# Performance work log

Measured on AMD Instinct MI355X. Metric: run time of the kernel, lower is better.

## Reference

```python
"""Hybrid bidirectional encoder block (Hymba-style parallel head groups).

Each layer: sandwich RMSNorm around (a) a token-mixing sub-layer whose single combined
input projection is partitioned into a Hyena order-2 group (bidirectional implicit long
convolution via FFT between short-conv gates) and a differential-attention group (rotary
q/k, two softmax maps per head, learned lambda), concatenated into one output projection;
and (b) a dense squared-ReLU MLP.

Inputs: x (BATCH, SEQ, D_MODEL) float32 plus per-layer parameters stacked on a leading DEPTH axis.
Output: (BATCH, SEQ, D_MODEL).
"""
import math
import jax
import jax.numpy as jnp
from jax import lax

D_MODEL = 1024
BATCH = 8
SEQ = 4096
DEPTH = 1

HYENA_WIDTH = D_MODEL // 2
ATTN_WIDTH = D_MODEL - HYENA_WIDTH
ATTN_HEAD_DIM = 64
ATTN_HEADS = ATTN_WIDTH // (2 * ATTN_HEAD_DIM)
IN_WIDTH = 3 * HYENA_WIDTH + 3 * ATTN_WIDTH
FILTER_EMB_DIM = 33
FILTER_ORDER = 64
FILTER_TARGET = 1e-2
FILTER_FAST_DECAY_PCT = 0.3
FILTER_SLOW_DECAY_PCT = 1.5
D_FF = 4 * D_MODEL
ROPE_THETA = 10000.0
Q_BLOCK = 128
NORM_EPS = 1e-6
SUBLN_EPS = 1e-5


F32 = jnp.float32


def rms_norm(x, gain, eps=NORM_EPS):
    xf = x.astype(F32)
    y = xf * lax.rsqrt(jnp.mean(xf * xf, axis=-1, keepdims=True) + eps)
    return (y * gain.astype(F32)).astype(x.dtype)


def short_conv_centred(u, w, b):
    L = u.shape[1]
    up = jnp.pad(u, ((0, 0), (1, 1), (0, 0)))
    return up[:, 0:L] * w[0] + up[:, 1:L + 1] * w[1] + up[:, 2:L + 2] * w[2] + b


def hyena_positional_features(L):
    bands = (FILTER_EMB_DIM - 1) // 2
    t = jnp.linspace(0.0, 1.0, L, dtype=F32)[:, None]
    w = (2.0 * math.pi / L) * jnp.arange(L, dtype=F32)[:, None]
    f = jnp.linspace(1e-4, bands - 1, bands, dtype=F32)[None, :]
    fw = f * w
    return jnp.concatenate([t, jnp.cos(fw), -jnp.sin(fw)], axis=-1)


def hyena_decay_window(L):
    t = jnp.linspace(0.0, 1.0, L, dtype=F32)[:, None]
    max_decay = math.log(FILTER_TARGET) / FILTER_FAST_DECAY_PCT
    min_decay = math.log(FILTER_TARGET) / FILTER_SLOW_DECAY_PCT
    deltas = jnp.linspace(min_decay, max_decay, HYENA_WIDTH, dtype=F32)[None, :]
    return jnp.exp(-t * jnp.abs(deltas))


def implicit_filters(z, decay, w1, b1, w2, b2, w3, b3, w4, freq):
    freq = freq.astype(F32)
    h = jnp.sin(freq * (z @ w1.astype(F32) + b1.astype(F32)))
    h = jnp.sin(freq * (h @ w2.astype(F32) + b2.astype(F32)))
    h = jnp.sin(freq * (h @ w3.astype(F32) + b3.astype(F32)))
    h = (h @ w4.astype(F32)).reshape(z.shape[0], 2, HYENA_WIDTH)
    h = h * decay[:, None, :]
    return h[:, 0], h[:, 1]


def fft_conv(u, h):
    L = u.shape[1]
    n = 2 * L
    uf = jnp.fft.rfft(u, n=n, axis=1)
    hf = jnp.fft.rfft(h, n=n, axis=0)
    return jnp.fft.irfft(uf * hf[None], n=n, axis=1)[:, :L]


def bidirectional_long_conv(u, h_fwd, h_bwd, bias):
    u32 = u.astype(F32)
    y_fwd = fft_conv(u32, h_fwd)
    y_bwd = jnp.flip(fft_conv(jnp.flip(u32, axis=1), h_bwd), axis=1)
    return y_fwd + y_bwd + u32 * bias.astype(F32)


def hyena_mixer(u, conv_w, conv_b, h_fwd, h_bwd, filt_bias):
    u = short_conv_centred(u, conv_w, conv_b)
    x0, x1, v = jnp.split(u, 3, axis=-1)
    y = bidirectional_long_conv(v * x1, h_fwd, h_bwd, filt_bias)
    return (y * x0.astype(F32)).astype(u.dtype)


def rope_tables(L):
    inv = ROPE_THETA ** (-jnp.arange(0, ATTN_HEAD_DIM, 2, dtype=F32) / ATTN_HEAD_DIM)
    ang = jnp.arange(L, dtype=F32)[:, None] * inv[None, :]
    ang = jnp.concatenate([ang, ang], axis=-1)
    return jnp.cos(ang), jnp.sin(ang)


def apply_rope(x, cos, sin):
    x = x.astype(F32)
    x1, x2 = jnp.split(x, 2, axis=-1)
    rot = jnp.concatenate([-x2, x1], axis=-1)
    return x * cos[None, :, None, None, :] + rot * sin[None, :, None, None, :]


def differential_attention(q, k, v, lam):
    B, S = q.shape[0], q.shape[1]
    nb = S // Q_BLOCK
    qb = q.reshape(B, nb, Q_BLOCK, ATTN_HEADS, 2, ATTN_HEAD_DIM).transpose(1, 0, 3, 4, 2, 5)
    kt = k.transpose(0, 2, 3, 1, 4)
    vt = v.astype(F32).transpose(0, 2, 1, 3)

    def block(q_blk):
        s = jnp.einsum('bhcqd,bhcsd->bhcqs', q_blk, kt)
        p = jax.nn.softmax(s, axis=-1)
        w = p[:, :, 0] - lam * p[:, :, 1]
        return jnp.einsum('bhqs,bhse->bhqe', w, vt)

    o = lax.map(block, qb)
    return o.transpose(1, 0, 3, 2, 4).reshape(B, S, ATTN_HEADS, 2 * ATTN_HEAD_DIM)


def setup_inputs(seed: int = 0) -> dict:
    key = jax.random.key(seed)
    ks = jax.random.split(key, 32)

    def nrm(k, shape, std):
        return std * jax.random.normal(k, shape, F32)

    def gain(k, n):
        return 1.0 + nrm(k, (DEPTH, n), 0.01)

    return {
        'x': jax.random.normal(ks[0], (BATCH, SEQ, D_MODEL), F32),
        'attn_pre_gain': gain(ks[1], D_MODEL),
        'attn_post_gain': gain(ks[2], D_MODEL),
        'w_in': nrm(ks[3], (DEPTH, D_MODEL, IN_WIDTH), D_MODEL ** -0.5),
        'conv_w': nrm(ks[4], (DEPTH, 3, 3 * HYENA_WIDTH), 3 ** -0.5),
        'conv_b': nrm(ks[5], (DEPTH, 3 * HYENA_WIDTH), 0.02),
        'filt_w1': nrm(ks[6], (DEPTH, FILTER_EMB_DIM, FILTER_ORDER), FILTER_EMB_DIM ** -0.5),
        'filt_b1': nrm(ks[7], (DEPTH, FILTER_ORDER), 0.1),
        'filt_w2': nrm(ks[8], (DEPTH, FILTER_ORDER, FILTER_ORDER), FILTER_ORDER ** -0.5),
        'filt_b2': nrm(ks[9], (DEPTH, FILTER_ORDER), 0.1),
        'filt_w3': nrm(ks[10], (DEPTH, FILTER_ORDER, FILTER_ORDER), FILTER_ORDER ** -0.5),
        'filt_b3': nrm(ks[11], (DEPTH, FILTER_ORDER), 0.1),
        'filt_w4': nrm(ks[12], (DEPTH, FILTER_ORDER, 2 * HYENA_WIDTH), 0.02),
        'filt_freq': 1.0 + nrm(ks[13], (DEPTH, FILTER_ORDER), 0.01),
        'filt_bias': nrm(ks[14], (DEPTH, HYENA_WIDTH), 1.0),
        'lam_q1': nrm(ks[15], (DEPTH, ATTN_HEAD_DIM), 0.1),
        'lam_k1': nrm(ks[16], (DEPTH, ATTN_HEAD_DIM), 0.1),
        'lam_q2': nrm(ks[17], (DEPTH, ATTN_HEAD_DIM), 0.1),
        'lam_k2': nrm(ks[18], (DEPTH, ATTN_HEAD_DIM), 0.1),
        'subln_gain': gain(ks[19], 2 * ATTN_HEAD_DIM),
        'w_out': nrm(ks[20], (DEPTH, HYENA_WIDTH + ATTN_WIDTH, D_MODEL), (HYENA_WIDTH + ATTN_WIDTH) ** -0.5),
        'mlp_pre_gain': gain(ks[21], D_MODEL),
        'mlp_post_gain': gain(ks[22], D_MODEL),
        'w_up': nrm(ks[23], (DEPTH, D_MODEL, D_FF), D_MODEL ** -0.5),
        'w_down': nrm(ks[24], (DEPTH, D_FF, D_MODEL), D_FF ** -0.5),
    }


def reference(x, attn_pre_gain, attn_post_gain, w_in, conv_w, conv_b, filt_w1, filt_b1, filt_w2, filt_b2,
              filt_w3, filt_b3, filt_w4, filt_freq, filt_bias, lam_q1, lam_k1, lam_q2, lam_k2, subln_gain,
              w_out, mlp_pre_gain, mlp_post_gain, w_up, w_down):
    B, S, _ = x.shape
    z = hyena_positional_features(S)
    decay = hyena_decay_window(S)
    cos, sin = rope_tables(S)
    scale = ATTN_HEAD_DIM ** -0.5
    for l in range(DEPTH):
        h = rms_norm(x, attn_pre_gain[l])
        proj = h @ w_in[l]
        u_hy = proj[..., :3 * HYENA_WIDTH]
        q, k, v = jnp.split(proj[..., 3 * HYENA_WIDTH:], 3, axis=-1)

        h_fwd, h_bwd = implicit_filters(z, decay, filt_w1[l], filt_b1[l], filt_w2[l], filt_b2[l],
                                        filt_w3[l], filt_b3[l], filt_w4[l], filt_freq[l])
        y_hy = hyena_mixer(u_hy, conv_w[l], conv_b[l], h_fwd, h_bwd, filt_bias[l])

        q = apply_rope(q.reshape(B, S, ATTN_HEADS, 2, ATTN_HEAD_DIM), cos, sin) * scale
        k = apply_rope(k.reshape(B, S, ATTN_HEADS, 2, ATTN_HEAD_DIM), cos, sin)
        v = v.reshape(B, S, ATTN_HEADS, 2 * ATTN_HEAD_DIM)
        lam_init = 0.8 - 0.6 * math.exp(-0.3 * l)
        lam = (jnp.exp(jnp.sum(lam_q1[l].astype(F32) * lam_k1[l].astype(F32)))
               - jnp.exp(jnp.sum(lam_q2[l].astype(F32) * lam_k2[l].astype(F32))) + lam_init)
        o = differential_attention(q, k, v, lam)
        o = rms_norm(o, subln_gain[l], SUBLN_EPS) * (1.0 - lam_init)
        y_attn = o.reshape(B, S, ATTN_WIDTH).astype(x.dtype)

        mix = jnp.concatenate([y_hy, y_attn], axis=-1) @ w_out[l]
        x = x + rms_norm(mix, attn_post_gain[l])

        h = rms_norm(x, mlp_pre_gain[l])
        y = jnp.square(jax.nn.relu(h @ w_up[l])) @ w_down[l]
        x = x + rms_norm(y, mlp_post_gain[l])
    return x
```

## Files before the change

### kernel.hip

```cpp
#include <hip/hip_runtime.h>
#include <hip/hip_cooperative_groups.h>
#include <cstdio>
#include <cstdint>
#include <cmath>
namespace cg = cooperative_groups;
#ifndef MK_COOP
#define MK_COOP 1
#endif
namespace pg8 {
#define PG8_LAS __attribute__((address_space(3)))
typedef unsigned short bf16_t;
typedef short bf16x8 __attribute__((ext_vector_type(8)));
typedef float f32x4 __attribute__((ext_vector_type(4)));
typedef unsigned u32x4 __attribute__((ext_vector_type(4)));
constexpr int BM = 256, BK = 64, HALF = 128, HTB = HALF * BK * 2  , STAGE_BYTES = 8 * HTB, NXCD = 8, WGM = 8;

__host__ __device__ __forceinline__ int lds_byte(int r, int c) { const int st = (r >> 4) * 2 + (c >> 5), rr = r & 15, cc = c & 31, ob = rr * 64 + cc * 2; return st * 1024 + (ob ^ (((ob >> 9) & 1) << 5)); }
__host__ __device__ __forceinline__ void stage_rc(int b, int& R, int& C) { const int st = b / 1024, sb = b % 1024, swz = sb ^ (((sb >> 9) & 1) << 5); R = (st >> 1) * 16 + swz / 64; C = (st & 1) * 32 + (swz % 64) / 2; }
__host__ __device__ __forceinline__ int perm32(int rho) { const int n = rho >> 4, i = rho & 15; return 8 * (i >> 2) + 4 * n + (i & 3); }

struct Unit { int pm, pn; };
struct Gemm { const bf16_t* A; const bf16_t* Bt; int M, N, K; };

struct StaticOrder {
// ... 53 lines not shown
                    for (int j = 0; j < 4; ++j) { ol[j] = (lo[j] * c[j] - hi[j] * s[j]) * sc; oh[j] = (hi[j] * c[j] + lo[j] * s[j]) * sc; }
                    u32x4 w; w.x = cvt_pk_bf16(ol[0], ol[1]); w.y = cvt_pk_bf16(ol[2], ol[3]); w.z = cvt_pk_bf16(oh[0], oh[1]); w.w = cvt_pk_bf16(oh[2], oh[3]);
                    *(u32x4*)(rowp + ((u.pn < 2) ? bj * HALF : bj * (64 * 8192))) = w; } }
    }
};
struct EpiUV {
    static constexpr bool PERM = true, AFTER_DRAIN = false;
    bf16_t* UT; bf16_t* VT;
    __device__ __forceinline__ void operator()(const f32x4 (&acc)[2][2][4][2], const Unit& u, int wr, int wc, int fr, int fq) const {
        const int row0 = u.pm * BM + wr * 64 + fr; const int col0 = u.pn * BM + wc * 32 + 8 * fq;
#pragma unroll
        for (int ai = 0; ai < 2; ++ai)
#pragma unroll
            for (int m = 0; m < 4; ++m) { const int row = row0 + ai * HALF + m * 16;
#pragma unroll
                for (int bj = 0; bj < 2; ++bj) { const int col = col0 + bj * HALF; bf16_t* p;
                    if (u.pm < 6) p = UT + (size_t)row * 32768 + col;
                    else { const int ev = row - 1536, hh = ev >> 7, ee = ev & 127, bb = col >> 12, pos = col & 4095;
                        p = VT + ((size_t)((bb * 4 + hh) * 64 + (pos >> 6)) * 8192 + ee * 64 + (pos & 48) + ((pos & 8) >> 1)); }
                    const f32x4 v0 = acc[ai][bj][m][0], v1 = acc[ai][bj][m][1];
                    u32x4 w; w.x = cvt_pk_bf16(v0[0], v0[1]); w.y = cvt_pk_bf16(v0[2], v0[3]); w.z = cvt_pk_bf16(v1[0], v1[1]); w.w = cvt_pk_bf16(v1[2], v1[3]);
                    if (u.pm < 6) *(u32x4*)p = w;
                    else { *(u32x2*)p = (u32x2){w.x, w.y}; *(u32x2*)(p + 8) = (u32x2){w.z, w.w}; } } }
    }
};
template <class Epi, class Sched, bool ALIGN_EPI = false, bool SP2 = false>
__device__ __forceinline__ void gemm_phase(PG8_LAS unsigned char* lds, const Gemm g, const Sched& S, const Epi& E) {
    const int tid = threadIdx.x, wid = __builtin_amdgcn_readfirstlane(tid >> 6), lane = tid & 63, wr = wid >> 2, wc = wid & 3, fr = lane & 15, fq = lane >> 4;
    const int K = g.K, nt = K / BK;
    unsigned voffA[2], voffB[2];
#pragma unroll
    for (int i = 0; i < 2; ++i) { int R, C; stage_rc(tid * 16 + i * 8192, R, C); const int Rb = Epi::PERM ? ((R & ~31) + perm32(R & 31)) : R;
        voffA[i] = (unsigned)(R * K + C) * 2u; voffB[i] = (unsigned)(Rb * K + C) * 2u; }
    const size_t kstep = (size_t)(BK * 2);
    const size_t hstep = (size_t)HALF * K * 2;
    const size_t tstep = 2 * hstep;
    const unsigned ldsw = (unsigned)wid * 1024u;
    const int aoff = lds_byte(wr * 64 + fr, fq * 8), boff = lds_byte(wc * 32 + fr, fq * 8);
#define PG8_SA(b, h) (((b) * 2 + (h)) * HTB)
#define PG8_SB(b, h) ((4 + (b) * 2 + (h)) * HTB)
#define PG8_STAGE(bufoff, gbase, voff) do { _Pragma("unroll") for (int _i = 0; _i < 2; ++_i) \
        __builtin_amdgcn_global_load_lds((const unsigned*)((const char*)(gbase) + (voff)[_i]), (PG8_LAS unsigned*)(lds + (bufoff) + ldsw + _i * 8192), 16, 0, 0); } while (0)
#define PG8_LDA(dst, b, h) do { _Pragma("unroll") for (int m = 0; m < 4; ++m) _Pragma("unroll") for (int k = 0; k < 2; ++k) dst[m][k] = *(const PG8_LAS bf16x8*)(lds + PG8_SA(b, h) + aoff + m * 2048 + k * 1024); } while (0)
#define PG8_LDB(dst, b, h) do { _Pragma("unroll") for (int n = 0; n < 2; ++n) _Pragma("unroll") for (int k = 0; k < 2; ++k) dst[n][k] = *(const PG8_LAS bf16x8*)(lds + PG8_SB(b, h) + boff + n * 2048 + k * 1024); } while (0)
#define PG8_MMA(ai, bj, At, Bt) do { __builtin_amdgcn_s_setprio(1); _Pragma("unroll") for (int m = 0; m < 4; ++m) _Pragma("unroll") for (int n = 0; n < 2; ++n) _Pragma("unroll") for (int k = 0; k < 2; ++k) \
        acc[ai][bj][m][n] = __builtin_amdgcn_mfma_f32_16x16x32_bf16(Bt[n][k], At[m][k], acc[ai][bj][m][n], 0, 0, 0); __builtin_amdgcn_s_setprio(0); } while (0)
// ... 85 lines not shown
    if constexpr (Epi::AFTER_DRAIN) { E.fused(acc, cur, wr, wc, fr, fq, lds, wid, lane); S.done(cur); }
#undef PG8_SA
#undef PG8_SB
#undef PG8_STAGE
#undef PG8_LDA
#undef PG8_LDB
#undef PG8_MMA
#undef PG8_WAIT_V
#undef PG8_WAIT_L
#undef PG8_BAR
#undef PG8_SCHED
}
}

constexpr int BATCH = 8, SEQ = 4096, DM = 1024, MTOK = BATCH * SEQ, HYW = 512, NIN = 3072, DFF = 4096;
constexpr int NWAVES = 8, NTHR = 512;
constexpr float NORM_EPS = 1e-6f, SUBLN_EPS = 1e-5f;
constexpr float QSCALE = 0.125f * 1.4426950408889634f;
constexpr int HRLEN = 8224;
constexpr size_t MiB = 1u << 20;
constexpr size_t WS_WIN = 0, WS_WOUT = 6 * MiB, WS_WUP = 8 * MiB, WS_WDOWN = 16 * MiB;
constexpr size_t WS_HR = 24 * MiB;
constexpr size_t WS_ROPE = 33 * MiB;
constexpr size_t WS_CTL = 34 * MiB, CTL_BYTES = 16384;
constexpr size_t WS_XN = 40 * MiB;
constexpr size_t WS_MO = 104 * MiB;
constexpr size_t WS_YT = 168 * MiB;
constexpr size_t WS_UVT = 200 * MiB;
constexpr size_t WS_QK = 328 * MiB;
constexpr size_t WS_KT = 360 * MiB;
constexpr size_t WS_VT = 296 * MiB;
constexpr size_t WS_MIX = 392 * MiB;
constexpr size_t WS_H = 200 * MiB;
constexpr size_t WS_END = 456 * MiB;
constexpr int LDS_BYTES = 135168;

#define LAS __attribute__((address_space(3)))
typedef unsigned short bf16;
typedef unsigned u32x4 __attribute__((ext_vector_type(4)));
typedef unsigned u32x2 __attribute__((ext_vector_type(2)));
typedef float f32x4 __attribute__((ext_vector_type(4)));
typedef float f32x16 __attribute__((ext_vector_type(16)));
typedef short bf16x8 __attribute__((ext_vector_type(8)));
typedef short s16x4 __attribute__((ext_vector_type(4)));

__device__ __forceinline__ unsigned f2bf(float f) { unsigned u = __builtin_bit_cast(unsigned, f); return (u + 0x7fffu + ((u >> 16) & 1u)) >> 16; }
__device__ __forceinline__ unsigned pk2(float lo, float hi) { return f2bf(lo) | (f2bf(hi) << 16); }
// ... 29 lines not shown
    const int c = lane & 7;
#pragma unroll
    for (int j = 0; j < 4; ++j) { const int n = (lane >> 3) + 8 * j; const LAS float* s = scr + (8 * c) * 33 + n;
        u32x4 o; o.x = pk2(s[0 * 33], s[1 * 33]); o.y = pk2(s[2 * 33], s[3 * 33]); o.z = pk2(s[4 * 33], s[5 * 33]); o.w = pk2(s[6 * 33], s[7 * 33]);
        *(u32x4*)(WT + (size_t)(n0 + n) * K + k0 + 8 * c) = o; }
    LDS_WAIT(); asm volatile("" ::: "memory");
}
__device__ __forceinline__ void rms_row_to_bf16(const float* xrow, const float* gain, bf16* orow, int lane) {
    const f32x4* xr = (const f32x4*)xrow + lane; const f32x4* gr = (const f32x4*)gain + lane;
    f32x4 v[4]; float s = 0.f;
#pragma unroll
    for (int j = 0; j < 4; ++j) { v[j] = xr[64 * j]; s += (v[j].x * v[j].x + v[j].y * v[j].y) + (v[j].z * v[j].z + v[j].w * v[j].w); }
    const float r = 1.0f / sqrtf(wave_sum(s) * (1.f / DM) + NORM_EPS);
    unsigned long long* o8 = (unsigned long long*)orow + lane;
#pragma unroll
    for (int j = 0; j < 4; ++j) { const f32x4 g = gr[64 * j];
        o8[64 * j] = (unsigned long long)pk2(v[j].x * r * g.x, v[j].y * r * g.y) | ((unsigned long long)pk2(v[j].z * r * g.z, v[j].w * r * g.w) << 32); }
}

__device__ __forceinline__ void filter_item(LAS unsigned char* lds, const Args& a, bf16* HR, int pg, int tid) {
    LAS float* Z = (LAS float*)lds;
    LAS float* HA = Z + 16 * 33;
    LAS float* HB = HA + 16 * 64;
    const float* w1 = a.in[6]; const float* b1 = a.in[7]; const float* w2 = a.in[8]; const float* b2 = a.in[9];
    const float* w3 = a.in[10]; const float* b3 = a.in[11]; const float* w4 = a.in[12]; const float* freq = a.in[13]; const float* fbias = a.in[14];
    const int t0 = 16 * pg;
    for (int i = tid; i < 16 * 33; i += NTHR) { const int p = i / 33, f = i % 33; const int pos = t0 + p; float val;
        if (f == 0) val = (float)pos * (1.0f / (float)(SEQ - 1));
        else { const int j = (f - 1) & 15; const float fj = 1e-4f + (float)j * ((15.0f - 1e-4f) / 15.0f); const float w = (6.283185307179586f / (float)SEQ) * (float)pos; const float arg = fj * w;
            val = (f <= 16) ? cosf(arg) : -sinf(arg); }
        Z[i] = val; }
    __syncthreads();
    for (int o = tid; o < 1024; o += NTHR) { const int p = o >> 6, n = o & 63; float acc = b1[n];
#pragma unroll 3
        for (int f = 0; f < 33; ++f) acc += Z[p * 33 + f] * w1[f * 64 + n];
        HA[o] = sinf(freq[n] * acc); }
    __syncthreads();
    for (int o = tid; o < 1024; o += NTHR) { const int p = o >> 6, n = o & 63; float acc = b2[n];
#pragma unroll 4
        for (int f = 0; f < 64; ++f) acc += HA[p * 64 + f] * w2[f * 64 + n];
        HB[o] = sinf(freq[n] * acc); }
    __syncthreads();
    for (int o = tid; o < 1024; o += NTHR) { const int p = o >> 6, n = o & 63; float acc = b3[n];
#pragma unroll 4
        for (int f = 0; f < 64; ++f) acc += HB[p * 64 + f] * w3[f * 64 + n];
        HA[o] = sinf(freq[n] * acc); }
    __syncthreads();
    {   const int c = tid;
        float af[16], ab[16];
#pragma unroll
        for (int p = 0; p < 16; ++p) { af[p] = 0.f; ab[p] = 0.f; }
#pragma unroll 2
        for (int k = 0; k < 64; ++k) { const float wf = w4[k * 1024 + c], wb = w4[k * 1024 + 512 + c];
#pragma unroll
            for (int p = 0; p < 16; ++p) { const float hv = HA[p * 64 + k]; af[p] += hv * wf; ab[p] += hv * wb; } }
        const float min_decay = -4.605170185988091f / 1.5f, max_decay = -4.605170185988091f / 0.3f;
        const float adelta = fabsf(min_decay + (float)c * ((max_decay - min_decay) / 511.0f));
        bf16* hr = HR + (size_t)c * HRLEN;
#pragma unroll
        for (int p = 0; p < 16; ++p) { const int pos = t0 + p; const float tl = (float)pos * (1.0f / (float)(SEQ - 1)); const float dec = expf(-tl * adelta);
            const float vf = af[p] * dec, vb = ab[p] * dec;
            if (pos == 0) hr[4096] = (bf16)f2bf(vf + vb + fbias[c]);
            else { hr[4096 - pos] = (bf16)f2bf(vf); hr[4096 + pos] = (bf16)f2bf(vb); } }
        if (pg == 0) { hr[0] = 0; for (int i = 8192; i < HRLEN; ++i) hr[i] = 0; }
    }
    __syncthreads();
}

namespace att {
constexpr int KP = 272, VP = 144, KBUF = 64 * KP, VBUF = 128 * VP, VOFF = 2 * KBUF;
constexpr int NT = SEQ / 64;
__device__ __forceinline__ float max3(float a, float b, float c) { return fmaxf(fmaxf(a, b), c); }
__device__ __forceinline__ float fadd_s(float a, float b) { float r; asm("v_add_f32_e32 %0, %1, %2" : "=v"(r) : "v"(a), "v"(b)); return r; }
#define SBAR() __builtin_amdgcn_sched_barrier(0)
__device__ __forceinline__ void v_load(bf16x8 (&vf)[4], const LAS unsigned char* vb, int ks) {
#pragma unroll
    for (int e = 0; e < 4; ++e) vf[e] = *(const LAS bf16x8*)(vb + e * 32 * VP + ks * 32);
}
__device__ __forceinline__ void pv_tile(f32x16 (&o)[4], const u32x4 (&P)[4], bf16x8 (&vf0)[4], const LAS unsigned char* vb) {
    bf16x8 vf1[4];
#pragma unroll
    for (int ks = 0; ks < 4; ++ks) { const bf16x8 pb = __builtin_bit_cast(bf16x8, P[ks]);
        if (ks == 0 || ks == 2) v_load(vf1, vb, ks + 1); else if (ks == 1) v_load(vf0, vb, 2);
        SBAR(); __builtin_amdgcn_s_setprio(1);
#pragma unroll
        for (int e = 0; e < 4; ++e) o[e] = __builtin_amdgcn_mfma_f32_32x32x16_bf16((ks & 1) ? vf1[e] : vf0[e], pb, o[e], 0, 0, 0);
        __builtin_amdgcn_s_setprio(0); SBAR(); }
}
__device__ __forceinline__ float xhalf_max(float v) { auto rr = __builtin_amdgcn_permlane32_swap(__float_as_uint(v), __float_as_uint(v), false, false); return fmaxf(__uint_as_float(rr[0]), __uint_as_float(rr[1])); }
__device__ __forceinline__ float xhalf_sum(float v) { auto rr = __builtin_amdgcn_permlane32_swap(__float_as_uint(v), __float_as_uint(v), false, false); return __uint_as_float(rr[0]) + __uint_as_float(rr[1]); }
constexpr int QOFF = 2 * KBUF + 3 * VBUF;
#define ATT_SLOT(T, PKW, PVW, PKL, PVL) do { const int t = (T); \
        const LAS unsigned char* kst = lds + (t & 1) * KBUF; \
        bf16x8 vf0[4]; \
        if (c == 1 && t > 0) { v_load(vf0, lds + VOFF + vprev + voff, 0); pv_tile(o, P, vf0, lds + VOFF + vprev + voff); } \
        if (t + 1 < NT && VAR != 4) { _Pragma("unroll") for (int i = 0; i < 2; ++i) { PKL[i] = *(const u32x4*)(gk[i] + (size_t)(t + 1) * 8192); PVL[i] = *(const u32x4*)(gv[i] + (size_t)(t + 1) * 8192); } } \
        SBAR(); \
        f32x16 s0, s1; \
        { const LAS unsigned char* kb = kst + r32 * KP + c * 128 + hi * 16; const LAS unsigned char* qb_ = lds + QOFF + wid * 4096 + lane * 16; \
          bf16x8 ka[4], kc2[4], qa[2], qc[2]; \
          qa[0] = *(const LAS bf16x8*)(qb_); qa[1] = *(const LAS bf16x8*)(qb_ + 1024); \
          ka[0] = *(const LAS bf16x8*)(kb); ka[1] = *(const LAS bf16x8*)(kb + 32 * KP); ka[2] = *(const LAS bf16x8*)(kb + 32); ka[3] = *(const LAS bf16x8*)(kb + 32 * KP + 32); \
          SBAR(); \
          qc[0] = *(const LAS bf16x8*)(qb_ + 2048); qc[1] = *(const LAS bf16x8*)(qb_ + 3072); \
          kc2[0] = *(const LAS bf16x8*)(kb + 64); kc2[1] = *(const LAS bf16x8*)(kb + 32 * KP + 64); kc2[2] = *(const LAS bf16x8*)(kb + 96); kc2[3] = *(const LAS bf16x8*)(kb + 32 * KP + 96); \
          __builtin_amdgcn_s_setprio(1); s0 = __builtin_amdgcn_mfma_f32_32x32x16_bf16(ka[0], qa[0], zero16, 0, 0, 0); s1 = __builtin_amdgcn_mfma_f32_32x32x16_bf16(ka[1], qa[0], zero16, 0, 0, 0); \
          s0 = __builtin_amdgcn_mfma_f32_32x32x16_bf16(ka[2], qa[1], s0, 0, 0, 0); s1 = __builtin_amdgcn_mfma_f32_32x32x16_bf16(ka[3], qa[1], s1, 0, 0, 0); \
          SBAR(); \
          s0 = __builtin_amdgcn_mfma_f32_32x32x16_bf16(kc2[0], qc[0], s0, 0, 0, 0); s1 = __builtin_amdgcn_mfma_f32_32x32x16_bf16(kc2[1], qc[0], s1, 0, 0, 0); \
          s0 = __builtin_amdgcn_mfma_f32_32x32x16_bf16(kc2[2], qc[1], s0, 0, 0, 0); s1 = __builtin_amdgcn_mfma_f32_32x32x16_bf16(kc2[3], qc[1], s1, 0, 0, 0); __builtin_amdgcn_s_setprio(0); } \
        if (c == 0) v_load(vf0, lds + VOFF + vcur + voff, 0); \
        SBAR(); \
        float mx = max3(s0[0], s1[0], s0[1]); \
        mx = max3(mx, s1[1], s0[2]); mx = max3(mx, s1[2], s0[3]); mx = max3(mx, s1[3], s0[4]); mx = max3(mx, s1[4], s0[5]); \
        mx = max3(mx, s1[5], s0[6]); mx = max3(mx, s1[6], s0[7]); mx = max3(mx, s1[7], s0[8]); mx = max3(mx, s1[8], s0[9]); \
        mx = max3(mx, s1[9], s0[10]); mx = max3(mx, s1[10], s0[11]); mx = max3(mx, s1[11], s0[12]); mx = max3(mx, s1[12], s0[13]); \
        mx = max3(mx, s1[13], s0[14]); mx = max3(mx, s1[14], s0[15]); mx = fmaxf(mx, s1[15]); \
        mx = xhalf_max(mx); \
        if (t == 0) { if (__any(fabsf(mx) > 8.0f)) { mref = mx; gen = true; } } \
        else if (__any(mx > mref + 8.0f)) { const float mnew = fmaxf(mx, mref); const float al = __builtin_amdgcn_exp2f(mref - mnew); \
            _Pragma("unroll") for (int e = 0; e < 4; ++e) _Pragma("unroll") for (int r = 0; r < 16; ++r) o[e][r] *= al; \
            lsum *= al; mref = mnew; gen = true; } \
        float ps0 = 0.f, ps1 = 0.f; \
        if (gen) { _Pragma("unroll") for (int r = 0; r < 16; ++r) { s0[r] = __builtin_amdgcn_exp2f(s0[r] - mref); s1[r] = __builtin_amdgcn_exp2f(s1[r] - mref); ps0 += s0[r]; ps0 += s1[r]; } } \
        else { _Pragma("unroll") for (int r = 0; r < 16; ++r) { s0[r] = __builtin_amdgcn_exp2f(s0[r]); s1[r] = __builtin_amdgcn_exp2f(s1[r]); ps0 += s0[r]; ps0 += s1[r]; } } \
        lsum += ps0 + ps1; \
        P[0] = (u32x4){cvtpk(s0[0], s0[1]), cvtpk(s0[2], s0[3]), cvtpk(s0[4], s0[5]), cvtpk(s0[6], s0[7])}; \
        P[1] = (u32x4){cvtpk(s0[8], s0[9]), cvtpk(s0[10], s0[11]), cvtpk(s0[12], s0[13]), cvtpk(s0[14], s0[15])}; \
        P[2] = (u32x4){cvtpk(s1[0], s1[1]), cvtpk(s1[2], s1[3]), cvtpk(s1[4], s1[5]), cvtpk(s1[6], s1[7])}; \
        P[3] = (u32x4){cvtpk(s1[8], s1[9]), cvtpk(s1[10], s1[11]), cvtpk(s1[12], s1[13]), cvtpk(s1[14], s1[15])}; \
        if (c == 0) pv_tile(o, P, vf0, lds + VOFF + vcur + voff); \
        if (t + 1 < NT && VAR != 4) { LAS unsigned char* kn = lds + ((t + 1) & 1) * KBUF; LAS unsigned char* vn = lds + vnext; \
            _Pragma("unroll") for (int i = 0; i < 2; ++i) { *(LAS u32x4*)(kn + lk[i]) = PKW[i]; *(LAS u32x4*)(vn + lv[i]) = PVW[i]; } } \
        { const int tmp = vprev; vprev = vcur; vcur = vnext; vnext = tmp; } \
        if (VAR != 3) __syncthreads(); \
    } while (0)
template <int VAR> __device__ __forceinline__ void unit(LAS unsigned char* lds, const bf16* QK, const bf16* KT, const bf16* VT, bf16* MIX, const float* sgain, float lam, int b, int h, int qb) {
    const int tid = threadIdx.x, lane = tid & 63, r32 = lane & 31, hi = lane >> 5; const int wid = __builtin_amdgcn_readfirstlane(tid >> 6);
    const int qsub = wid & 3, c = wid >> 2;
    const size_t rowbase = (size_t)b * SEQ; const int q0 = qb * 128 + qsub * 32;
    { const bf16* qp = QK + (rowbase + q0 + r32) * 512 + h * 128 + c * 64 + hi * 8;
#pragma unroll
      for (int ds = 0; ds < 4; ++ds) *(LAS bf16x8*)(lds + QOFF + wid * 4096 + ds * 1024 + lane * 16) = *(const bf16x8*)(qp + ds * 16); }
    const bf16* gk[2]; const bf16* gv[2]; int lk[2], lv[2];
#pragma unroll
    for (int i = 0; i < 2; ++i) { const int id = tid + NTHR * i; const int kr = id >> 4, kc = id & 15; const int ve = id >> 3, vc = id & 7;
        gk[i] = KT + (size_t)(b * 4 + h) * 64 * 8192 + id * 8; lk[i] = kr * KP + kc * 16;
        gv[i] = VT + (size_t)(b * 4 + h) * 64 * 8192 + id * 8; lv[i] = VOFF + ve * VP + vc * 16; }
    u32x4 pkA[2], pvA[2];
#pragma unroll
    for (int i = 0; i < 2; ++i) { pkA[i] = *(const u32x4*)gk[i]; pvA[i] = *(const u32x4*)gv[i]; }
#pragma unroll
    for (int i = 0; i < 2; ++i) { *(LAS u32x4*)(lds + lk[i]) = pkA[i]; *(LAS u32x4*)(lds + lv[i]) = pvA[i]; }
    __syncthreads();
    f32x16 o[4];
#pragma unroll
    for (int e = 0; e < 4; ++e) o[e] = (f32x16){};
    const f32x16 zero16 = (f32x16){};
    float mref = 0.f, lsum = 0.f; bool gen = false;
    u32x4 P[4];
#pragma unroll
    for (int ks = 0; ks < 4; ++ks) P[ks] = (u32x4){0u, 0u, 0u, 0u};
    int vcur = 0, vprev = 2 * VBUF, vnext = VBUF;
    const int voff = r32 * VP + hi * 16;
    for (int tt = 0; tt < NT; ++tt) {
        ATT_SLOT(tt, pkA, pvA, pkA, pvA);
    }
    if (c == 1) { bf16x8 vf0[4]; v_load(vf0, lds + VOFF + vprev + voff, 0); pv_tile(o, P, vf0, lds + VOFF + vprev + voff); }
    __syncthreads();
    lsum = xhalf_sum(lsum);
    const float sc = (c == 0) ? (1.0f / lsum) : (lam / lsum);
    LAS float* X = (LAS float*)lds + qsub * (128 * 32);
    if (c == 1) {
#pragma unroll
        for (int e = 0; e < 4; ++e)
#pragma unroll
            for (int r = 0; r < 16; ++r) { const int ee = 32 * e + (r & 3) + 8 * (r >> 2) + 4 * hi; X[ee * 32 + r32] = o[e][r] * sc; } }
    __syncthreads();
    if (c == 0) { float ss = 0.f;
#pragma unroll
        for (int e = 0; e < 4; ++e)
#pragma unroll
            for (int r = 0; r < 16; ++r) { const int ee = 32 * e + (r & 3) + 8 * (r >> 2) + 4 * hi; const float v = o[e][r] * sc - X[ee * 32 + r32]; o[e][r] = v; ss += v * v; }
        ss = xhalf_sum(ss);
        const float rs = (1.0f / sqrtf(ss * (1.0f / 128.0f) + SUBLN_EPS)) * 0.8f;
        bf16* op = MIX + (rowbase + q0 + r32) * 1024 + 512 + h * 128;
#pragma unroll
        for (int e = 0; e < 4; ++e)
#pragma unroll
// ... 241 lines not shown
    }
    SEAM(2);
#ifndef DUP_P3
#define DUP_P3 1
#endif
    if (IN(3)) for (int rep3 = 0; rep3 < DUP_P3; ++rep3) {
        LAS unsigned short* scr = (LAS unsigned short*)(lds + wave * 16384);
        for (int it = gw; it < 8 * (MTOK / 64); it += NGW) { const int ct = it & 7, mt = it >> 3; const int c0 = 64 * ct, m0 = 64 * mt;
#pragma unroll
            for (int i = 0; i < 8; ++i) { const int cc = 8 * i + (lane >> 3), mch = lane & 7; const u32x4 v = *(const u32x4*)(YT + (size_t)(c0 + cc) * MTOK + m0 + 8 * mch);
                LAS unsigned* d = (LAS unsigned*)(scr + cc * 66 + 8 * mch); d[0] = v.x; d[1] = v.y; d[2] = v.z; d[3] = v.w; }
            LDS_WAIT(); asm volatile("" ::: "memory");
#pragma unroll
            for (int i = 0; i < 8; ++i) { const int mm = 8 * i + (lane >> 3), cch = lane & 7; const LAS unsigned short* s = scr + (8 * cch) * 66 + mm;
                u32x4 o; o.x = (unsigned)s[0] | ((unsigned)s[66] << 16); o.y = (unsigned)s[2 * 66] | ((unsigned)s[3 * 66] << 16);
                o.z = (unsigned)s[4 * 66] | ((unsigned)s[5 * 66] << 16); o.w = (unsigned)s[6 * 66] | ((unsigned)s[7 * 66] << 16);
                *(u32x4*)(MIX + (size_t)(m0 + mm) * 1024 + c0 + 8 * cch) = o; }
            LDS_WAIT(); asm volatile("" ::: "memory"); }
        __syncthreads();
    }
    SEAM(3);
    if (IN(4)) {
        pg8::Gemm g{MIX, Wout_t, MTOK, DM, DM}; pg8::StaticOrder S; S.init(MTOK, DM, G, bx);
        pg8::EpiBf16<0> E{MO, DM};
        pg8::gemm_phase<pg8::EpiBf16<0>, pg8::StaticOrder, true, true>(lds, g, S, E);
    }
    SEAM(4);
#ifndef DUP_P5
#define DUP_P5 1
#endif
    if (IN(5)) for (int rep5 = 0; rep5 < DUP_P5; ++rep5) {
        const f32x4* gp = (const f32x4*)a.in[2] + lane; const f32x4* gm = (const f32x4*)a.in[21] + lane;
        for (int m = gw; m < MTOK; m += NGW) {
            const f32x4* xr = (const f32x4*)(x + (size_t)m * DM) + lane; const u32x2* mr = (const u32x2*)(MO + (size_t)m * DM) + lane;
            f32x4 v[4], y[4]; float s = 0.f;
#pragma unroll
            for (int j = 0; j < 4; ++j) { v[j] = xr[64 * j]; const u32x2 w = mr[64 * j]; y[j] = (f32x4){bflo(w.x), bfhi(w.x), bflo(w.y), bfhi(w.y)};
                s += (y[j].x * y[j].x + y[j].y * y[j].y) + (y[j].z * y[j].z + y[j].w * y[j].w); }
            const float r = 1.0f / sqrtf(wave_sum(s) * (1.f / DM) + NORM_EPS); float s2 = 0.f;
            f32x4* orow = (f32x4*)(a.out + (size_t)m * DM) + lane;
#pragma unroll
            for (int j = 0; j < 4; ++j) { const f32x4 g = gp[64 * j]; v[j] = v[j] + y[j] * r * g; orow[64 * j] = v[j];
                s2 += (v[j].x * v[j].x + v[j].y * v[j].y) + (v[j].z * v[j].z + v[j].w * v[j].w); }
            const float r2 = 1.0f / sqrtf(wave_sum(s2) * (1.f / DM) + NORM_EPS);
            unsigned long long* o8 = (unsigned long long*)(XN + (size_t)m * DM) + lane;
#pragma unroll
            for (int j = 0; j < 4; ++j) { const f32x4 g = gm[64 * j];
                o8[64 * j] = (unsigned long long)pk2(v[j].x * r2 * g.x, v[j].y * r2 * g.y) | ((unsigned long long)pk2(v[j].z * r2 * g.z, v[j].w * r2 * g.w) << 32); }
        }
    }
    SEAM(5);
#ifndef DUP_P6
#define DUP_P6 1
#endif
    if (IN(6)) for (int rep6 = 0; rep6 < DUP_P6; ++rep6) {
        pg8::Gemm g{XN, Wup_t, MTOK, DFF, DM}; pg8::StaticOrder S; S.init(MTOK, DFF, G, bx);
        pg8::EpiBf16<1> E{HB, DFF};
        pg8::gemm_phase<pg8::EpiBf16<1>, pg8::StaticOrder, true, true>(lds, g, S, E);
    }
    SEAM(6);
    if (IN(7)) {
        pg8::Gemm g{HB, Wdown_t, MTOK, DM, DFF}; pg8::StaticOrder S; S.init(MTOK, DM, G, bx);
        pg8::EpiBf16<0> E{MO, DM};
        pg8::gemm_phase<pg8::EpiBf16<0>, pg8::StaticOrder, true, true>(lds, g, S, E);
    }
    SEAM(7);
    if (IN(8)) {
        const f32x4* gp = (const f32x4*)a.in[22] + lane;
        for (int m = gw; m < MTOK; m += NGW) {
            f32x4* orow = (f32x4*)(a.out + (size_t)m * DM) + lane; const u32x2* mr = (const u32x2*)(MO + (size_t)m * DM) + lane;
            f32x4 v[4], y[4]; float s = 0.f;
#pragma unroll
            for (int j = 0; j < 4; ++j) { v[j] = orow[64 * j]; const u32x2 w = mr[64 * j]; y[j] = (f32x4){bflo(w.x), bfhi(w.x), bflo(w.y), bfhi(w.y)};
                s += (y[j].x * y[j].x + y[j].y * y[j].y) + (y[j].z * y[j].z + y[j].w * y[j].w); }
            const float r = 1.0f / sqrtf(wave_sum(s) * (1.f / DM) + NORM_EPS);
#pragma unroll
            for (int j = 0; j < 4; ++j) { const f32x4 g = gp[64 * j]; orow[64 * j] = v[j] + y[j] * r * g; }
        }
    }
#undef IN
#undef SEAM
}

constexpr int NPHASE = 9;
extern "C" void kernel_launch(void* const* d_in, const int* in_sizes, int n_in, void* d_out, int out_size, void* d_ws, size_t ws_size, hipStream_t stream) {
    static int grid = 0;
    if (grid == 0) {
        if (n_in != 25 || in_sizes[0] != MTOK * DM || out_size != MTOK * DM || ws_size < WS_END) {
            fprintf(stderr, "kernel_launch: unexpected shapes (n_in %d in0 %d out %d ws %zu)\n", n_in, n_in > 0 ? in_sizes[0] : -1, out_size, ws_size); grid = -1; return; }
        int dev = 0, cus = 0, per_cu = 0;
        hipGetDevice(&dev); hipDeviceGetAttribute(&cus, hipDeviceAttributeMultiprocessorCount, dev);
        hipFuncSetAttribute((const void*)fwd_kernel, hipFuncAttributeMaxDynamicSharedMemorySize, LDS_BYTES);
        hipOccupancyMaxActiveBlocksPerMultiprocessor(&per_cu, (const void*)fwd_kernel, NTHR, LDS_BYTES);
        if (per_cu < 1) { fprintf(stderr, "kernel_launch: occupancy query says %d blocks/CU\n", per_cu); per_cu = 1; }
        (void)hipGetLastError();
        grid = cus * 1;
    }
    if (grid < 0) return;
    Args a{};
    for (int i = 0; i < 25; ++i) a.in[i] = (const float*)d_in[i];
    a.out = (float*)d_out; a.ws = (unsigned char*)d_ws;
// ... 11 lines not shown
```

Before: 1.609 ms.

## Fuse post-norms into GEMM epilogues, prefetch attention two tiles ahead, stage filter weights

The out-projection and down-projection GEMM epilogues now compute row sum-of-squares with atomics. They wait on a per-panel counter so all four column tiles contribute, then apply RMSNorm, the residual add and the next pre-norm in place. This removes two separate elementwise passes and the bf16 round trip through an intermediate buffer. The attention loop is unrolled by two so K/V global loads are issued two tiles ahead, and its barrier becomes an explicit waitcnt plus s_barrier. The filter MLP weights are staged in LDS and the last layer's weight loads are batched. The cross-workgroup spin-wait risks stalls or deadlock if the four tiles of a panel are not co-resident, and the wait gives up after a bounded number of spins.

```diff
diff --git a/kernel.hip b/kernel.hip
--- a/kernel.hip
+++ b/kernel.hip
@@ -99,6 +99,83 @@
                     u32x4 w; w.x = cvt_pk_bf16(v0[0], v0[1]); w.y = cvt_pk_bf16(v0[2], v0[3]); w.z = cvt_pk_bf16(v1[0], v1[1]); w.w = cvt_pk_bf16(v1[2], v1[3]);
                     if (u.pm < 6) *(u32x4*)p = w;
                     else { *(u32x2*)p = (u32x2){w.x, w.y}; *(u32x2*)(p + 8) = (u32x2){w.z, w.w}; } } }
+    }
+};
+
+__device__ __forceinline__ void panel_sumsq(const f32x4 (&acc)[2][2][4][2], float* ss, unsigned* cnt, const Unit& u, int wr, int fr, int fq, int lane) {
+#pragma unroll
+    for (int ai = 0; ai < 2; ++ai)
+#pragma unroll
+        for (int m = 0; m < 4; ++m) { float s = 0.f;
+#pragma unroll
+            for (int bj = 0; bj < 2; ++bj)
+#pragma unroll
+                for (int n = 0; n < 2; ++n) { const f32x4 x = acc[ai][bj][m][n]; s += (x[0] * x[0] + x[1] * x[1]) + (x[2] * x[2] + x[3] * x[3]); }
+            s += __shfl_xor(s, 16); s += __shfl_xor(s, 32);
+            if (fq == 0) __hip_atomic_fetch_add(ss + u.pm * BM + ai * HALF + wr * 64 + m * 16 + fr, s, __ATOMIC_RELAXED, __HIP_MEMORY_SCOPE_AGENT); }
+    asm volatile("s_waitcnt vmcnt(0)" ::: "memory");
+    __syncthreads();
+    if (threadIdx.x == 0) { __hip_atomic_fetch_add(cnt + u.pm, 1u, __ATOMIC_RELAXED, __HIP_MEMORY_SCOPE_AGENT);
+        unsigned spins = 0;
+        while (__hip_atomic_load(cnt + u.pm, __ATOMIC_RELAXED, __HIP_MEMORY_SCOPE_AGENT) < 4u) { __builtin_amdgcn_s_sleep(8); if (++spins > (1u << 20)) break; } }
+    __syncthreads();
+}
+struct EpiNormRes {
+    static constexpr bool PERM = true, AFTER_DRAIN = false;
+    float* out; const float* gain; float* ss; unsigned* cnt; float eps;
+    __device__ __forceinline__ void operator()(f32x4 (&acc)[2][2][4][2], const Unit& u, int wr, int wc, int fr, int fq) const {
+        const int lane = fq * 16 + fr;
+        panel_sumsq(acc, ss, cnt, u, wr, fr, fq, lane);
+        const int row0 = u.pm * BM + wr * 64 + fr; const int col0 = u.pn * BM + wc * 32 + 8 * fq;
+        f32x4 g[2][2];
+#pragma unroll
+        for (int bj = 0; bj < 2; ++bj) { g[bj][0] = *(const f32x4*)(gain + col0 + bj * HALF); g[bj][1] = *(const f32x4*)(gain + col0 + bj * HALF + 4); }
+#pragma unroll
+        for (int ai = 0; ai < 2; ++ai)
+#pragma unroll
+            for (int m = 0; m < 4; ++m) { const int row = row0 + ai * HALF + m * 16;
+                const float r = 1.0f / sqrtf(__hip_atomic_load(ss + row, __ATOMIC_RELAXED, __HIP_MEMORY_SCOPE_AGENT) * (1.0f / 1024.0f) + eps);
+                float* rowp = out + (size_t)row * 1024 + col0;
+#pragma unroll
+                for (int bj = 0; bj < 2; ++bj) { const f32x4 b0 = *(const f32x4*)(rowp + bj * HALF), b1 = *(const f32x4*)(rowp + bj * HALF + 4);
+                    *(f32x4*)(rowp + bj * HALF) = b0 + acc[ai][bj][m][0] * r * g[bj][0]; *(f32x4*)(rowp + bj * HALF + 4) = b1 + acc[ai][bj][m][1] * r * g[bj][1]; } }
+    }
+};
+struct EpiNormResNorm {
+    static constexpr bool PERM = true, AFTER_DRAIN = false;
+    const float* base; float* out; bf16_t* xn; const float* g1; const float* g2; float* ss1; float* ss2; unsigned* cnt1; unsigned* cnt2; float eps;
+    __device__ __forceinline__ void operator()(f32x4 (&acc)[2][2][4][2], const Unit& u, int wr, int wc, int fr, int fq) const {
+        const int lane = fq * 16 + fr;
+        panel_sumsq(acc, ss1, cnt1, u, wr, fr, fq, lane);
+        const int row0 = u.pm * BM + wr * 64 + fr; const int col0 = u.pn * BM + wc * 32 + 8 * fq;
+        { f32x4 g[2][2];
+#pragma unroll
+          for (int bj = 0; bj < 2; ++bj) { g[bj][0] = *(const f32x4*)(g1 + col0 + bj * HALF); g[bj][1] = *(const f32x4*)(g1 + col0 + bj * HALF + 4); }
+#pragma unroll
+          for (int ai = 0; ai < 2; ++ai)
+#pragma unroll
+            for (int m = 0; m < 4; ++m) { const int row = row0 + ai * HALF + m * 16;
+                const float r = 1.0f / sqrtf(__hip_atomic_load(ss1 + row, __ATOMIC_RELAXED, __HIP_MEMORY_SCOPE_AGENT) * (1.0f / 1024.0f) + eps);
+                const float* bp = base + (size_t)row * 1024 + col0; float* rowp = out + (size_t)row * 1024 + col0;
+#pragma unroll
+                for (int bj = 0; bj < 2; ++bj) { const f32x4 b0 = *(const f32x4*)(bp + bj * HALF), b1 = *(const f32x4*)(bp + bj * HALF + 4);
+                    const f32x4 x0 = b0 + acc[ai][bj][m][0] * r * g[bj][0], x1 = b1 + acc[ai][bj][m][1] * r * g[bj][1];
+                    acc[ai][bj][m][0] = x0; acc[ai][bj][m][1] = x1;
+                    *(f32x4*)(rowp + bj * HALF) = x0; *(f32x4*)(rowp + bj * HALF + 4) = x1; } } }
+        panel_sumsq(acc, ss2, cnt2, u, wr, fr, fq, lane);
+        { f32x4 g[2][2];
+#pragma unroll
+          for (int bj = 0; bj < 2; ++bj) { g[bj][0] = *(const f32x4*)(g2 + col0 + bj * HALF); g[bj][1] = *(const f32x4*)(g2 + col0 + bj * HALF + 4); }
+#pragma unroll
+          for (int ai = 0; ai < 2; ++ai)
+#pragma unroll
+            for (int m = 0; m < 4; ++m) { const int row = row0 + ai * HALF + m * 16;
+                const float r = 1.0f / sqrtf(__hip_atomic_load(ss2 + row, __ATOMIC_RELAXED, __HIP_MEMORY_SCOPE_AGENT) * (1.0f / 1024.0f) + eps);
+                bf16_t* xp = xn + (size_t)row * 1024 + col0;
+#pragma unroll
+                for (int bj = 0; bj < 2; ++bj) { const f32x4 v0 = acc[ai][bj][m][0] * r * g[bj][0], v1 = acc[ai][bj][m][1] * r * g[bj][1];
+                    u32x4 w; w.x = cvt_pk_bf16(v0[0], v0[1]); w.y = cvt_pk_bf16(v0[2], v0[3]); w.z = cvt_pk_bf16(v1[0], v1[1]); w.w = cvt_pk_bf16(v1[2], v1[3]);
+                    *(u32x4*)(xp + bj * HALF) = w; } } }
     }
 };
 template <class Epi, class Sched, bool ALIGN_EPI = false, bool SP2 = false>
@@ -230,7 +307,8 @@
 constexpr size_t WS_WIN = 0, WS_WOUT = 6 * MiB, WS_WUP = 8 * MiB, WS_WDOWN = 16 * MiB;
 constexpr size_t WS_HR = 24 * MiB;
 constexpr size_t WS_ROPE = 33 * MiB;
-constexpr size_t WS_CTL = 34 * MiB, CTL_BYTES = 16384;
+constexpr size_t WS_CTL = 34 * MiB, CTL_BYTES = 16384 + 3 * 131072;
+constexpr size_t CTL_CNT = 14336, CTL_SS = 16384;
 constexpr size_t WS_XN = 40 * MiB;
 constexpr size_t WS_MO = 104 * MiB;
 constexpr size_t WS_YT = 168 * MiB;
@@ -306,9 +384,14 @@
     LAS float* Z = (LAS float*)lds;
     LAS float* HA = Z + 16 * 33;
     LAS float* HB = HA + 16 * 64;
+    LAS float* W1 = HB + 16 * 64;
+    LAS float* W2 = W1 + 33 * 64;
+    LAS float* W3 = W2 + 64 * 64;
     const float* w1 = a.in[6]; const float* b1 = a.in[7]; const float* w2 = a.in[8]; const float* b2 = a.in[9];
     const float* w3 = a.in[10]; const float* b3 = a.in[11]; const float* w4 = a.in[12]; const float* freq = a.in[13]; const float* fbias = a.in[14];
     const int t0 = 16 * pg;
+    for (int i = tid; i < 33 * 64; i += NTHR) W1[i] = w1[i];
+    for (int i = tid; i < 64 * 64; i += NTHR) { W2[i] = w2[i]; W3[i] = w3[i]; }
     for (int i = tid; i < 16 * 33; i += NTHR) { const int p = i / 33, f = i % 33; const int pos = t0 + p; float val;
         if (f == 0) val = (float)pos * (1.0f / (float)(SEQ - 1));
         else { const int j = (f - 1) & 15; const float fj = 1e-4f + (float)j * ((15.0f - 1e-4f) / 15.0f); const float w = (6.283185307179586f / (float)SEQ) * (float)pos; const float arg = fj * w;
@@ -317,27 +400,30 @@
     __syncthreads();
     for (int o = tid; o < 1024; o += NTHR) { const int p = o >> 6, n = o & 63; float acc = b1[n];
 #pragma unroll 3
-        for (int f = 0; f < 33; ++f) acc += Z[p * 33 + f] * w1[f * 64 + n];
+        for (int f = 0; f < 33; ++f) acc += Z[p * 33 + f] * W1[f * 64 + n];
         HA[o] = sinf(freq[n] * acc); }
     __syncthreads();
     for (int o = tid; o < 1024; o += NTHR) { const int p = o >> 6, n = o & 63; float acc = b2[n];
 #pragma unroll 4
-        for (int f = 0; f < 64; ++f) acc += HA[p * 64 + f] * w2[f * 64 + n];
+        for (int f = 0; f < 64; ++f) acc += HA[p * 64 + f] * W2[f * 64 + n];
         HB[o] = sinf(freq[n] * acc); }
     __syncthreads();
     for (int o = tid; o < 1024; o += NTHR) { const int p = o >> 6, n = o & 63; float acc = b3[n];
 #pragma unroll 4
-        for (int f = 0; f < 64; ++f) acc += HB[p * 64 + f] * w3[f * 64 + n];
+        for (int f = 0; f < 64; ++f) acc += HB[p * 64 + f] * W3[f * 64 + n];
         HA[o] = sinf(freq[n] * acc); }
     __syncthreads();
     {   const int c = tid;
         float af[16], ab[16];
 #pragma unroll
         for (int p = 0; p < 16; ++p) { af[p] = 0.f; ab[p] = 0.f; }
-#pragma unroll 2
-        for (int k = 0; k < 64; ++k) { const float wf = w4[k * 1024 + c], wb = w4[k * 1024 + 512 + c];
-#pragma unroll
-            for (int p = 0; p < 16; ++p) { const float hv = HA[p * 64 + k]; af[p] += hv * wf; ab[p] += hv * wb; } }
+        for (int k0 = 0; k0 < 64; k0 += 8) { float wf[8], wb[8];
+#pragma unroll
+            for (int kk = 0; kk < 8; ++kk) { wf[kk] = w4[(k0 + kk) * 1024 + c]; wb[kk] = w4[(k0 + kk) * 1024 + 512 + c]; }
+#pragma unroll
+            for (int kk = 0; kk < 8; ++kk)
+#pragma unroll
+                for (int p = 0; p < 16; ++p) { const float hv = HA[p * 64 + k0 + kk]; af[p] += hv * wf[kk]; ab[p] += hv * wb[kk]; } }
         const float min_decay = -4.605170185988091f / 1.5f, max_decay = -4.605170185988091f / 0.3f;
         const float adelta = fabsf(min_decay + (float)c * ((max_decay - min_decay) / 511.0f));
         bf16* hr = HR + (size_t)c * HRLEN;
@@ -377,8 +463,8 @@
 #define ATT_SLOT(T, PKW, PVW, PKL, PVL) do { const int t = (T); \
         const LAS unsigned char* kst = lds + (t & 1) * KBUF; \
         bf16x8 vf0[4]; \
-        if (c == 1 && t > 0) { v_load(vf0, lds + VOFF + vprev + voff, 0); pv_tile(o, P, vf0, lds + VOFF + vprev + voff); } \
-        if (t + 1 < NT && VAR != 4) { _Pragma("unroll") for (int i = 0; i < 2; ++i) { PKL[i] = *(const u32x4*)(gk[i] + (size_t)(t + 1) * 8192); PVL[i] = *(const u32x4*)(gv[i] + (size_t)(t + 1) * 8192); } } \
+        if (c == 1 && t > 0 && VAR != 5) { v_load(vf0, lds + VOFF + vprev + voff, 0); pv_tile(o, P, vf0, lds + VOFF + vprev + voff); } \
+        if (t + 2 < NT && VAR != 4) { _Pragma("unroll") for (int i = 0; i < 2; ++i) { PKL[i] = *(const u32x4*)(gk[i] + (size_t)(t + 2) * 8192); PVL[i] = *(const u32x4*)(gv[i] + (size_t)(t + 2) * 8192); } } \
         SBAR(); \
         f32x16 s0, s1; \
         { const LAS unsigned char* kb = kst + r32 * KP + c * 128 + hi * 16; const LAS unsigned char* qb_ = lds + QOFF + wid * 4096 + lane * 16; \
@@ -393,9 +479,9 @@
           SBAR(); \
           s0 = __builtin_amdgcn_mfma_f32_32x32x16_bf16(kc2[0], qc[0], s0, 0, 0, 0); s1 = __builtin_amdgcn_mfma_f32_32x32x16_bf16(kc2[1], qc[0], s1, 0, 0, 0); \
           s0 = __builtin_amdgcn_mfma_f32_32x32x16_bf16(kc2[2], qc[1], s0, 0, 0, 0); s1 = __builtin_amdgcn_mfma_f32_32x32x16_bf16(kc2[3], qc[1], s1, 0, 0, 0); __builtin_amdgcn_s_setprio(0); } \
-        if (c == 0) v_load(vf0, lds + VOFF + vcur + voff, 0); \
+        if (c == 0 && VAR != 5) v_load(vf0, lds + VOFF + vcur + voff, 0); \
         SBAR(); \
-        float mx = max3(s0[0], s1[0], s0[1]); \
+        if (VAR != 6) { float mx = max3(s0[0], s1[0], s0[1]); \
         mx = max3(mx, s1[1], s0[2]); mx = max3(mx, s1[2], s0[3]); mx = max3(mx, s1[3], s0[4]); mx = max3(mx, s1[4], s0[5]); \
         mx = max3(mx, s1[5], s0[6]); mx = max3(mx, s1[6], s0[7]); mx = max3(mx, s1[7], s0[8]); mx = max3(mx, s1[8], s0[9]); \
         mx = max3(mx, s1[9], s0[10]); mx = max3(mx, s1[10], s0[11]); mx = max3(mx, s1[11], s0[12]); mx = max3(mx, s1[12], s0[13]); \
@@ -408,16 +494,16 @@
         float ps0 = 0.f, ps1 = 0.f; \
         if (gen) { _Pragma("unroll") for (int r = 0; r < 16; ++r) { s0[r] = __builtin_amdgcn_exp2f(s0[r] - mref); s1[r] = __builtin_amdgcn_exp2f(s1[r] - mref); ps0 += s0[r]; ps0 += s1[r]; } } \
         else { _Pragma("unroll") for (int r = 0; r < 16; ++r) { s0[r] = __builtin_amdgcn_exp2f(s0[r]); s1[r] = __builtin_amdgcn_exp2f(s1[r]); ps0 += s0[r]; ps0 += s1[r]; } } \
-        lsum += ps0 + ps1; \
+        lsum += ps0 + ps1; } \
         P[0] = (u32x4){cvtpk(s0[0], s0[1]), cvtpk(s0[2], s0[3]), cvtpk(s0[4], s0[5]), cvtpk(s0[6], s0[7])}; \
         P[1] = (u32x4){cvtpk(s0[8], s0[9]), cvtpk(s0[10], s0[11]), cvtpk(s0[12], s0[13]), cvtpk(s0[14], s0[15])}; \
         P[2] = (u32x4){cvtpk(s1[0], s1[1]), cvtpk(s1[2], s1[3]), cvtpk(s1[4], s1[5]), cvtpk(s1[6], s1[7])}; \
         P[3] = (u32x4){cvtpk(s1[8], s1[9]), cvtpk(s1[10], s1[11]), cvtpk(s1[12], s1[13]), cvtpk(s1[14], s1[15])}; \
-        if (c == 0) pv_tile(o, P, vf0, lds + VOFF + vcur + voff); \
+        if (c == 0 && VAR != 5) pv_tile(o, P, vf0, lds + VOFF + vcur + voff); \
         if (t + 1 < NT && VAR != 4) { LAS unsigned char* kn = lds + ((t + 1) & 1) * KBUF; LAS unsigned char* vn = lds + vnext; \
             _Pragma("unroll") for (int i = 0; i < 2; ++i) { *(LAS u32x4*)(kn + lk[i]) = PKW[i]; *(LAS u32x4*)(vn + lv[i]) = PVW[i]; } } \
         { const int tmp = vprev; vprev = vcur; vcur = vnext; vnext = tmp; } \
-        if (VAR != 3) __syncthreads(); \
+        if (VAR != 3) { asm volatile("s_waitcnt lgkmcnt(0)\n\ts_barrier" ::: "memory"); } \
     } while (0)
 template <int VAR> __device__ __forceinline__ void unit(LAS unsigned char* lds, const bf16* QK, const bf16* KT, const bf16* VT, bf16* MIX, const float* sgain, float lam, int b, int h, int qb) {
     const int tid = threadIdx.x, lane = tid & 63, r32 = lane & 31, hi = lane >> 5; const int wid = __builtin_amdgcn_readfirstlane(tid >> 6);
@@ -431,9 +517,11 @@
     for (int i = 0; i < 2; ++i) { const int id = tid + NTHR * i; const int kr = id >> 4, kc = id & 15; const int ve = id >> 3, vc = id & 7;
         gk[i] = KT + (size_t)(b * 4 + h) * 64 * 8192 + id * 8; lk[i] = kr * KP + kc * 16;
         gv[i] = VT + (size_t)(b * 4 + h) * 64 * 8192 + id * 8; lv[i] = VOFF + ve * VP + vc * 16; }
-    u32x4 pkA[2], pvA[2];
+    u32x4 pkA[2], pvA[2], pkB[2], pvB[2];
 #pragma unroll
     for (int i = 0; i < 2; ++i) { pkA[i] = *(const u32x4*)gk[i]; pvA[i] = *(const u32x4*)gv[i]; }
+#pragma unroll
+    for (int i = 0; i < 2; ++i) { pkB[i] = *(const u32x4*)(gk[i] + 8192); pvB[i] = *(const u32x4*)(gv[i] + 8192); }
 #pragma unroll
     for (int i = 0; i < 2; ++i) { *(LAS u32x4*)(lds + lk[i]) = pkA[i]; *(LAS u32x4*)(lds + lv[i]) = pvA[i]; }
     __syncthreads();
@@ -447,8 +535,9 @@
     for (int ks = 0; ks < 4; ++ks) P[ks] = (u32x4){0u, 0u, 0u, 0u};
     int vcur = 0, vprev = 2 * VBUF, vnext = VBUF;
     const int voff = r32 * VP + hi * 16;
-    for (int tt = 0; tt < NT; ++tt) {
-        ATT_SLOT(tt, pkA, pvA, pkA, pvA);
+    for (int tt = 0; tt < NT; tt += 2) {
+        ATT_SLOT(tt, pkB, pvB, pkA, pvA);
+        ATT_SLOT(tt + 1, pkA, pvA, pkB, pvB);
     }
     if (c == 1) { bf16x8 vf0[4]; v_load(vf0, lds + VOFF + vprev + voff, 0); pv_tile(o, P, vf0, lds + VOFF + vprev + voff); }
     __syncthreads();
@@ -736,34 +825,11 @@
     SEAM(3);
     if (IN(4)) {
         pg8::Gemm g{MIX, Wout_t, MTOK, DM, DM}; pg8::StaticOrder S; S.init(MTOK, DM, G, bx);
-        pg8::EpiBf16<0> E{MO, DM};
-        pg8::gemm_phase<pg8::EpiBf16<0>, pg8::StaticOrder, true, true>(lds, g, S, E);
+        float* ssb = (float*)(ws + WS_CTL + CTL_SS); unsigned* cntb = (unsigned*)(ws + WS_CTL + CTL_CNT);
+        pg8::EpiNormResNorm E{x, a.out, XN, a.in[2], a.in[21], ssb, ssb + MTOK, cntb, cntb + 128, NORM_EPS};
+        pg8::gemm_phase<pg8::EpiNormResNorm, pg8::StaticOrder, true, true>(lds, g, S, E);
     }
     SEAM(4);
-#ifndef DUP_P5
-#define DUP_P5 1
-#endif
-    if (IN(5)) for (int rep5 = 0; rep5 < DUP_P5; ++rep5) {
-        const f32x4* gp = (const f32x4*)a.in[2] + lane; const f32x4* gm = (const f32x4*)a.in[21] + lane;
-        for (int m = gw; m < MTOK; m += NGW) {
-            const f32x4* xr = (const f32x4*)(x + (size_t)m * DM) + lane; const u32x2* mr = (const u32x2*)(MO + (size_t)m * DM) + lane;
-            f32x4 v[4], y[4]; float s = 0.f;
-#pragma unroll
-            for (int j = 0; j < 4; ++j) { v[j] = xr[64 * j]; const u32x2 w = mr[64 * j]; y[j] = (f32x4){bflo(w.x), bfhi(w.x), bflo(w.y), bfhi(w.y)};
-                s += (y[j].x * y[j].x + y[j].y * y[j].y) + (y[j].z * y[j].z + y[j].w * y[j].w); }
-            const float r = 1.0f / sqrtf(wave_sum(s) * (1.f / DM) + NORM_EPS); float s2 = 0.f;
-            f32x4* orow = (f32x4*)(a.out + (size_t)m * DM) + lane;
-#pragma unroll
-            for (int j = 0; j < 4; ++j) { const f32x4 g = gp[64 * j]; v[j] = v[j] + y[j] * r * g; orow[64 * j] = v[j];
-                s2 += (v[j].x * v[j].x + v[j].y * v[j].y) + (v[j].z * v[j].z + v[j].w * v[j].w); }
-            const float r2 = 1.0f / sqrtf(wave_sum(s2) * (1.f / DM) + NORM_EPS);
-            unsigned long long* o8 = (unsigned long long*)(XN + (size_t)m * DM) + lane;
-#pragma unroll
-            for (int j = 0; j < 4; ++j) { const f32x4 g = gm[64 * j];
-                o8[64 * j] = (unsigned long long)pk2(v[j].x * r2 * g.x, v[j].y * r2 * g.y) | ((unsigned long long)pk2(v[j].z * r2 * g.z, v[j].w * r2 * g.w) << 32); }
-        }
-    }
-    SEAM(5);
 #ifndef DUP_P6
 #define DUP_P6 1
 #endif
@@ -775,22 +841,9 @@
     SEAM(6);
     if (IN(7)) {
         pg8::Gemm g{HB, Wdown_t, MTOK, DM, DFF}; pg8::StaticOrder S; S.init(MTOK, DM, G, bx);
-        pg8::EpiBf16<0> E{MO, DM};
-        pg8::gemm_phase<pg8::EpiBf16<0>, pg8::StaticOrder, true, true>(lds, g, S, E);
-    }
-    SEAM(7);
-    if (IN(8)) {
-        const f32x4* gp = (const f32x4*)a.in[22] + lane;
-        for (int m = gw; m < MTOK; m += NGW) {
-            f32x4* orow = (f32x4*)(a.out + (size_t)m * DM) + lane; const u32x2* mr = (const u32x2*)(MO + (size_t)m * DM) + lane;
-            f32x4 v[4], y[4]; float s = 0.f;
-#pragma unroll
-            for (int j = 0; j < 4; ++j) { v[j] = orow[64 * j]; const u32x2 w = mr[64 * j]; y[j] = (f32x4){bflo(w.x), bfhi(w.x), bflo(w.y), bfhi(w.y)};
-                s += (y[j].x * y[j].x + y[j].y * y[j].y) + (y[j].z * y[j].z + y[j].w * y[j].w); }
-            const float r = 1.0f / sqrtf(wave_sum(s) * (1.f / DM) + NORM_EPS);
-#pragma unroll
-            for (int j = 0; j < 4; ++j) { const f32x4 g = gp[64 * j]; orow[64 * j] = v[j] + y[j] * r * g; }
-        }
+        float* ssb = (float*)(ws + WS_CTL + CTL_SS); unsigned* cntb = (unsigned*)(ws + WS_CTL + CTL_CNT);
+        pg8::EpiNormRes E{a.out, a.in[22], ssb + 2 * MTOK, cntb + 256, NORM_EPS};
+        pg8::gemm_phase<pg8::EpiNormRes, pg8::StaticOrder, true, true>(lds, g, S, E);
     }
 #undef IN
 #undef SEAM
```

Result: faster. 1.560 ms (-3.0%).
